# Kernel tuning notes

Measured on AMD Instinct MI355X. Metric: run time of the kernel, lower is better.

Reference implementation:

```python
import math
import jax
import jax.numpy as jnp
from jax import lax
import numpy as np

D_MODEL = 2048
BATCH = 4
SEQ = 2048
DEPTH = 2

CTX_LEN = 256
GRID_W = 64
EPS = 1e-6
N_BRANCH = 3

POOL_WINDOWS = (2, 4, 8, 16)
POOL_WIDTH = D_MODEL // 2
POOL_GROUP = POOL_WIDTH // len(POOL_WINDOWS)

DIFF_HEADS = 8
DIFF_HEAD_DIM = 64
DIFF_VDIM = 2 * DIFF_HEAD_DIM
DIFF_WIDTH = DIFF_HEADS * DIFF_VDIM
ROPE_THETA = 10000.0
Q_BLOCK = 128

GLA_HEADS = 4
GLA_DV = D_MODEL // 2 // GLA_HEADS
GLA_DK = GLA_DV // 2
GLA_KW = GLA_HEADS * GLA_DK
GLA_VW = GLA_HEADS * GLA_DV
GLA_RANK = 16
GLA_NORMALIZER = 16.0
GLA_CHUNK = 64

IN_SIZES = (POOL_WIDTH, POOL_WIDTH,
            DIFF_WIDTH, DIFF_WIDTH, DIFF_WIDTH, DIFF_WIDTH,
            GLA_KW, GLA_KW, GLA_VW, GLA_VW,
            GLA_RANK, GLA_RANK,
            N_BRANCH * D_MODEL)
D_IN = sum(IN_SIZES)


def split_in(z):
    idx = np.cumsum(IN_SIZES)[:-1].tolist()
    return jnp.split(z, idx, axis=-1)


def rms_norm(x, gain):
    xf = x.astype(jnp.float32)
    y = xf * lax.rsqrt(jnp.mean(xf * xf, axis=-1, keepdims=True) + EPS)
    return (y * gain.astype(jnp.float32)).astype(x.dtype)


def axial_rope(rows, cols):
    n_freq = DIFF_HEAD_DIM // 4
    inv = ROPE_THETA ** (-jnp.arange(n_freq, dtype=jnp.float32) / n_freq)
    ang = jnp.concatenate([rows.astype(jnp.float32)[:, None] * inv,
                           cols.astype(jnp.float32)[:, None] * inv], axis=-1)
    return jnp.cos(ang), jnp.sin(ang)


def apply_rope(t, cos, sin):
    half = DIFF_HEAD_DIM // 2
    tf = t.astype(jnp.float32)
    t1, t2 = tf[..., :half], tf[..., half:]
    cs = cos[None, :, None, None, :]
    sn = sin[None, :, None, None, :]
    return jnp.concatenate([t1 * cs - t2 * sn, t2 * cs + t1 * sn], axis=-1).astype(t.dtype)


def pool_mix(u, w_grp, scale):
    B, L, _ = u.shape
    uf = u.astype(jnp.float32)
    cs = jnp.concatenate([jnp.zeros_like(uf[:, :1]), jnp.cumsum(uf, axis=1)], axis=1)
    t = jnp.arange(L)
    groups = []
    for gi, w in enumerate(POOL_WINDOWS):
        sl = slice(gi * POOL_GROUP, (gi + 1) * POOL_GROUP)
        hi = jnp.clip(t + w // 2, 0, L)
        lo = jnp.clip(t - w // 2, 0, L)
        cnt = (hi - lo).astype(jnp.float32)[None, :, None]
        mean = (cs[:, hi, sl] - cs[:, lo, sl]) / cnt
        groups.append(mean - uf[:, :, sl])
    d = jnp.stack(groups, axis=2)
    y = jnp.einsum('blgc,gcd->blgd', d, w_grp.astype(jnp.float32)).reshape(B, L, POOL_WIDTH)
    return (y * scale.astype(jnp.float32)).astype(u.dtype)


def diff_attend(q, k, v, lam):
    s = jnp.einsum('bqhjd,bkhjd->bhjqk', q, k).astype(jnp.float32) * DIFF_HEAD_DIM ** -0.5
    p = jax.nn.softmax(s, axis=-1)
    a = p[:, :, 0] - lam * p[:, :, 1]
    return jnp.einsum('bhqk,bkhe->bqhe', a.astype(v.dtype), v)


def diff_post(o, subln, lambda_init):
    B, L = o.shape[:2]
    return (rms_norm(o, subln) * (1.0 - lambda_init)).reshape(B, L, DIFF_WIDTH)


def gla_log_decay(lr, w2, b):
    return jax.nn.log_sigmoid((lr @ w2 + b).astype(jnp.float32)) / GLA_NORMALIZER


def gla_chunk_scan(q, k, v, g, s0):
    B, L, H, _ = q.shape
    n = L // GLA_CHUNK
    C = GLA_CHUNK

    def chunks(t):
        return jnp.moveaxis(t.reshape(B, n, C, H, t.shape[-1]), 1, 0)

    lower = jnp.tril(jnp.ones((C, C), dtype=bool))[None, :, :, None, None]

    def step(s, inp):
        qc, kc, vc, gc = inp
        b = jnp.cumsum(gc, axis=1)
        o = jnp.einsum('bthk,bhkv->bthv', qc * jnp.exp(b), s)
        rel = jnp.exp(jnp.where(lower, b[:, :, None] - b[:, None], -jnp.inf))
        att = jnp.einsum('bthk,btshk,bshk->bhts', qc, rel, kc)
        o = o + jnp.einsum('bhts,bshv->bthv', att, vc)
        b_last = b[:, -1]
        s = s * jnp.exp(b_last)[..., None] + jnp.einsum(
            'bshk,bshv->bhkv', kc * jnp.exp(b_last[:, None] - b), vc)
        return s, o

    s, o = lax.scan(step, s0, (chunks(q), chunks(k), chunks(v), chunks(g)))
    return jnp.moveaxis(o, 0, 1).reshape(B, L, H, v.shape[-1]), s


def gla_final_state(k, v, g):
    b = jnp.cumsum(g, axis=1)
    return jnp.einsum('blhk,blhv->bhkv', k * jnp.exp(b[:, -1:] - b), v)


def gla_post(o, gain, gate):
    B, L = o.shape[:2]
    return rms_norm(o, gain).reshape(B, L, GLA_VW).astype(gate.dtype) * jax.nn.silu(gate)


def flip(t):
    return jnp.flip(t, axis=1)


def merge_branches(pool_o, diff_o, gla_o, mg, wbp, wbd, wbg, w_out):
    gp, gd, gg = jnp.split(jax.nn.sigmoid(mg), N_BRANCH, axis=-1)
    y = gp * (pool_o @ wbp) + gd * (diff_o @ wbd) + gg * (gla_o @ wbg)
    return y @ w_out


def hybrid_layer(x, ctx, c, c_ctx, cos, sin, norm_g, w_ada, b_ada, w_in, pool_w, pool_scale,
                 q_norm, k_norm, lam_q1, lam_k1, lam_q2, lam_k2, subln,
                 wgf, bgf, wgb, bgb, gla_norm, wbp, wbd, wbg, w_out,
                 lambda_init, need_ctx_out):
    B, L, _ = x.shape
    Lc = ctx.shape[1]
    shift, scale, gate = jnp.split(jax.nn.silu(c) @ w_ada + b_ada, 3, axis=-1)
    shift_c, scale_c, gate_c = jnp.split(jax.nn.silu(c_ctx) @ w_ada + b_ada, 3, axis=-1)
    h = rms_norm(x, norm_g) * (1.0 + scale[:, None]) + shift[:, None]
    hc = rms_norm(ctx, norm_g) * (1.0 + scale_c) + shift_c
    (pu, pg, dq, dk, dv, dg, gq, gk, gv, gg, glf, glb, mg) = split_in(h @ w_in)
    (pu_c, pg_c, dq_c, dk_c, dv_c, dg_c, gq_c, gk_c, gv_c, gg_c, glf_c, glb_c, mg_c) = split_in(hc @ w_in)

    pool_l = pool_mix(pu, pool_w, pool_scale) * jax.nn.silu(pg)

    def qk_heads(t, gain):
        return rms_norm(t.reshape(t.shape[0], t.shape[1], DIFF_HEADS, 2, DIFF_HEAD_DIM), gain)

    lam = (jnp.exp(jnp.sum(lam_q1.astype(jnp.float32) * lam_k1.astype(jnp.float32)))
           - jnp.exp(jnp.sum(lam_q2.astype(jnp.float32) * lam_k2.astype(jnp.float32)))
           + lambda_init)
    q_l = apply_rope(qk_heads(dq, q_norm), cos, sin)
    k_l = apply_rope(qk_heads(dk, k_norm), cos, sin)
    v_l = dv.reshape(B, L, DIFF_HEADS, DIFF_VDIM)
    k_c = qk_heads(dk_c, k_norm)
    v_c = dv_c.reshape(B, Lc, DIFF_HEADS, DIFF_VDIM)
    k_all = jnp.concatenate([k_c, k_l], axis=1)
    v_all = jnp.concatenate([v_c, v_l], axis=1)
    nb = L // Q_BLOCK
    qb = jnp.swapaxes(q_l.reshape(B, nb, Q_BLOCK, DIFF_HEADS, 2, DIFF_HEAD_DIM), 0, 1)
    o_l = lax.map(lambda qq: diff_attend(qq, k_all, v_all, lam), qb)
    o_l = jnp.swapaxes(o_l, 0, 1).reshape(B, L, DIFF_HEADS, DIFF_VDIM)
    diff_l = diff_post(o_l, subln, lambda_init) * jax.nn.silu(dg)

    def gla_inputs(tq, tk, tv, tlf, tlb):
        n = tq.shape[1]
        q_ = (tq.astype(jnp.float32) * GLA_DK ** -0.5).reshape(B, n, GLA_HEADS, GLA_DK)
        k_ = tk.astype(jnp.float32).reshape(B, n, GLA_HEADS, GLA_DK)
        v_ = tv.astype(jnp.float32).reshape(B, n, GLA_HEADS, GLA_DV)
        gf_ = gla_log_decay(tlf, wgf, bgf).reshape(B, n, GLA_HEADS, GLA_DK)
        gb_ = gla_log_decay(tlb, wgb, bgb).reshape(B, n, GLA_HEADS, GLA_DK)
        return q_, k_, v_, gf_, gb_

    ql, kl, vl, gfl, gbl = gla_inputs(gq, gk, gv, glf, glb)
    qc, kc, vc, gfc, gbc = gla_inputs(gq_c, gk_c, gv_c, glf_c, glb_c)
    s0 = jnp.zeros((B, GLA_HEADS, GLA_DK, GLA_DV), jnp.float32)
    if need_ctx_out:
        oc_f, s_f = gla_chunk_scan(qc, kc, vc, gfc, s0)
        oc_b, s_b = gla_chunk_scan(flip(qc), flip(kc), flip(vc), flip(gbc), s0)
        gla_c = gla_post(oc_f + flip(oc_b), gla_norm, gg_c)
    else:
        s_f = gla_final_state(kc, vc, gfc)
        s_b = gla_final_state(flip(kc), flip(vc), flip(gbc))
    ol_f, _ = gla_chunk_scan(ql, kl, vl, gfl, s_f)
    ol_b, _ = gla_chunk_scan(flip(ql), flip(kl), flip(vl), flip(gbl), s_b)
    gla_l = gla_post(ol_f + flip(ol_b), gla_norm, gg)

    x_new = x + gate[:, None] * merge_branches(pool_l, diff_l, gla_l, mg, wbp, wbd, wbg, w_out)
    if need_ctx_out:
        pool_c = pool_mix(pu_c, pool_w, pool_scale) * jax.nn.silu(pg_c)
        q_c = qk_heads(dq_c, q_norm)
        o_c = diff_attend(q_c, k_c, v_c, lam)
        diff_c = diff_post(o_c, subln, lambda_init) * jax.nn.silu(dg_c)
        ctx_new = ctx + gate_c * merge_branches(pool_c, diff_c, gla_c, mg_c, wbp, wbd, wbg, w_out)
    else:
        ctx_new = ctx
    return x_new, ctx_new


def setup_inputs(seed: int = 0) -> dict:
    key = jax.random.key(seed)
    ks = jax.random.split(key, 32)
    D = D_MODEL
    NL = DEPTH

    def nrm(k, shape, s):
        return jax.random.normal(k, shape, jnp.float32) * s

    return {
        "x": nrm(ks[0], (BATCH, SEQ, D), 1.0),
        "c": nrm(ks[1], (BATCH, D), 1.0),
        "ctx": nrm(ks[2], (BATCH, CTX_LEN, D), 1.0),
        "c_ctx": nrm(ks[3], (D,), 1.0),
        "norm_g": 1.0 + nrm(ks[4], (NL, D), 0.02),
        "w_ada": nrm(ks[5], (NL, D, 3 * D), 0.5 * D ** -0.5),
        "b_ada": nrm(ks[6], (NL, 3 * D), 0.01),
        "w_in": nrm(ks[7], (NL, D, D_IN), D ** -0.5),
        "pool_w": nrm(ks[8], (NL, len(POOL_WINDOWS), POOL_GROUP, POOL_GROUP), POOL_GROUP ** -0.5),
        "pool_scale": 1.0 + nrm(ks[9], (NL, POOL_WIDTH), 0.02),
        "diff_q_norm": 1.0 + nrm(ks[10], (NL, DIFF_HEAD_DIM), 0.02),
        "diff_k_norm": 1.0 + nrm(ks[11], (NL, DIFF_HEAD_DIM), 0.02),
        "diff_lam_q1": nrm(ks[12], (NL, DIFF_HEAD_DIM), 0.1),
        "diff_lam_k1": nrm(ks[13], (NL, DIFF_HEAD_DIM), 0.1),
        "diff_lam_q2": nrm(ks[14], (NL, DIFF_HEAD_DIM), 0.1),
        "diff_lam_k2": nrm(ks[15], (NL, DIFF_HEAD_DIM), 0.1),
        "diff_subln": 1.0 + nrm(ks[16], (NL, DIFF_VDIM), 0.02),
        "gla_w_gate_f": nrm(ks[17], (NL, GLA_RANK, GLA_KW), GLA_RANK ** -0.5),
        "gla_b_gate_f": nrm(ks[18], (NL, GLA_KW), 0.01),
        "gla_w_gate_b": nrm(ks[19], (NL, GLA_RANK, GLA_KW), GLA_RANK ** -0.5),
        "gla_b_gate_b": nrm(ks[20], (NL, GLA_KW), 0.01),
        "gla_norm": 1.0 + nrm(ks[21], (NL, GLA_DV), 0.02),
        "w_branch_pool": nrm(ks[22], (NL, POOL_WIDTH, D), POOL_WIDTH ** -0.5),
        "w_branch_diff": nrm(ks[23], (NL, DIFF_WIDTH, D), DIFF_WIDTH ** -0.5),
        "w_branch_gla": nrm(ks[24], (NL, GLA_VW, D), GLA_VW ** -0.5),
        "w_out": nrm(ks[25], (NL, D, D), D ** -0.5),
    }


def reference(x, c, ctx, c_ctx, norm_g, w_ada, b_ada, w_in, pool_w, pool_scale,
              diff_q_norm, diff_k_norm, diff_lam_q1, diff_lam_k1, diff_lam_q2, diff_lam_k2,
              diff_subln, gla_w_gate_f, gla_b_gate_f, gla_w_gate_b, gla_b_gate_b, gla_norm,
              w_branch_pool, w_branch_diff, w_branch_gla, w_out):
    L = x.shape[1]
# ... rest of the reference not shown
```

## Files before the change

### kernel.hip

```cpp
#include <hip/hip_runtime.h>
#include <hip/hip_cooperative_groups.h>
#include <cstdio>
#include <cstdint>
namespace cg = cooperative_groups;

#ifndef MK_N_LAUNCHES
#define MK_N_LAUNCHES 1
#endif

#define LAS __attribute__((address_space(3)))
typedef unsigned short bf16_t;
typedef short bf16x8 __attribute__((ext_vector_type(8)));
typedef float f32x4 __attribute__((ext_vector_type(4)));
typedef float f32x16 __attribute__((ext_vector_type(16)));
typedef unsigned u32x4 __attribute__((ext_vector_type(4)));
typedef unsigned u32x2 __attribute__((ext_vector_type(2)));

constexpr int DM = 2048, NB = 4, SEQ = 2048, LC = 256, ML = NB * SEQ, MC = NB * LC, MT = ML + MC;
constexpr int DIN = 15392, NZ = 15616;
constexpr int ZC_PU = 0, ZC_PG = 1024, ZC_DQ = 2048, ZC_DK = 3072, ZC_DV = 4096, ZC_DG = 5120, ZC_GQ = 6144, ZC_GK = 6656, ZC_GV = 7168, ZC_GG = 8192, ZC_LR = 9216, ZC_MG = 9472;
constexpr int LK = LC + SEQ;
constexpr float EPS = 1e-6f, LOG2E = 1.4426950408889634f;
constexpr int NPH = 15;

constexpr size_t SZ_WIN = (size_t)NZ * DM * 2, SZ_WB = (size_t)3 * DM * 1024 * 2, SZ_WOUT = (size_t)DM * DM * 2, SZ_POOLT = (size_t)4 * 256 * 256 * 2;
constexpr size_t OFF_WIN = 0;
constexpr size_t OFF_WB = OFF_WIN + 2 * SZ_WIN;
constexpr size_t OFF_WOUT = OFF_WB + 2 * SZ_WB;
constexpr size_t OFF_POOLT = OFF_WOUT + 2 * SZ_WOUT;
constexpr size_t OFF_MOD = OFF_POOLT + 2 * SZ_POOLT;
constexpr size_t OFF_SCAL = OFF_MOD + (size_t)2 * 5 * 6144 * 4;
constexpr size_t OFF_H = OFF_SCAL + 256;
constexpr size_t OFF_Z = OFF_H + (size_t)MT * DM * 2;
constexpr size_t OFF_QN = OFF_Z + (size_t)MT * NZ * 2;
constexpr size_t OFF_QNC = OFF_QN + (size_t)ML * 1024 * 2;
constexpr size_t OFF_KN = OFF_QNC + (size_t)MC * 1024 * 2;
constexpr size_t OFF_VT = OFF_KN + (size_t)MT * 1024 * 2;
constexpr size_t SZ_G = (size_t)MT * 512 * 2;
constexpr size_t OFF_GQ = OFF_VT + (size_t)MT * 1024 * 2;
constexpr size_t OFF_GK = OFF_GQ + 2 * SZ_G;
constexpr size_t OFF_GH = OFF_GK + 2 * SZ_G;
constexpr size_t OFF_DEC = OFF_GH + 2 * SZ_G;
constexpr size_t OFF_OF = OFF_DEC + (size_t)2 * 144 * 512 * 4;
constexpr size_t OFF_DPOOL = OFF_OF + 2 * (size_t)MT * 1024 * 2;
constexpr size_t OFF_POOLO = OFF_DPOOL + (size_t)MT * 1024 * 2;
constexpr size_t OFF_DIFFO = OFF_POOLO + (size_t)MT * 1024 * 2;
constexpr size_t OFF_GLAO = OFF_DIFFO + (size_t)MT * 1024 * 2;
constexpr size_t OFF_YACC = OFF_GLAO + (size_t)MT * 1024 * 2;
constexpr size_t OFF_X1 = OFF_YACC + (size_t)MT * DM * 4;
constexpr size_t OFF_PGATE = OFF_X1 + (size_t)MT * DM * 4;
constexpr size_t OFF_BAR = OFF_PGATE + (size_t)MT * 1024 * 2;
constexpr size_t BAR_BYTES = 16384;
constexpr size_t OFF_GVT = OFF_BAR + BAR_BYTES;
constexpr size_t WS_END = OFF_GVT + (size_t)MT * 1024 * 2;

constexpr int LDS_BYTES = 135168;

#define BID opaque_s((int)blockIdx.x)
__device__ __forceinline__ unsigned char* opaque_ptr(unsigned char* p) { asm volatile("" : "+s"(p)); return p; }
__device__ __forceinline__ int opaque_s(int v) { asm volatile("" : "+s"(v)); return v; }
__device__ __forceinline__ int opaque_tid() { int t = threadIdx.x; asm volatile("" : "+v"(t)); return t; }
typedef float f32x2_t __attribute__((ext_vector_type(2))); typedef __bf16 bf16x2_t __attribute__((ext_vector_type(2)));
__device__ __forceinline__ unsigned cvt_pk_bf16(float lo, float hi) { f32x2_t v = {lo, hi}; bf16x2_t b = __builtin_convertvector(v, bf16x2_t); return __builtin_bit_cast(unsigned, b); }
__device__ __forceinline__ bf16_t f2bf(float f) { return (bf16_t)(cvt_pk_bf16(f, 0.f) & 0xffffu); }
__device__ __forceinline__ float bf2f(bf16_t v) { return __builtin_bit_cast(float, (unsigned)v << 16); }
__device__ __forceinline__ float bflo(unsigned u) { return __builtin_bit_cast(float, u << 16); }
__device__ __forceinline__ float bfhi(unsigned u) { return __builtin_bit_cast(float, u & 0xffff0000u); }
__device__ __forceinline__ float silu_f(float x) { return x / (1.f + __expf(-x)); }
__device__ __forceinline__ float sigmoid_f(float x) { return 1.f / (1.f + __expf(-x)); }
__device__ __forceinline__ float logsig_f(float a) { return fminf(a, 0.f) - log1pf(__expf(-fabsf(a))); }
__device__ __forceinline__ float wave_sum(float v) {
#pragma unroll
    for (int o = 1; o < 64; o <<= 1) v += __shfl_xor(v, o);
    return v;
}
__device__ __forceinline__ float wave_max(float v) {
#pragma unroll
    for (int o = 1; o < 64; o <<= 1) v = fmaxf(v, __shfl_xor(v, o));
    return v;
}
__device__ __forceinline__ void unpack8(u32x4 w, float* f) { f[0] = bflo(w.x); f[1] = bfhi(w.x); f[2] = bflo(w.y); f[3] = bfhi(w.y); f[4] = bflo(w.z); f[5] = bfhi(w.z); f[6] = bflo(w.w); f[7] = bfhi(w.w); }

namespace pg8 {
constexpr int BM = 256, BK = 64, HALF = 128, HTB = HALF * BK * 2, STAGE_BYTES = 8 * HTB, NXCD = 8, WGM = 8;
__host__ __device__ __forceinline__ int lds_byte(int r, int c) { const int st = (r >> 4) * 2 + (c >> 5), rr = r & 15, cc = c & 31, ob = rr * 64 + cc * 2; return st * 1024 + (ob ^ (((ob >> 9) & 1) << 5)); }
__host__ __device__ __forceinline__ void stage_rc(int b, int& R, int& C) { const int st = b / 1024, sb = b % 1024, swz = sb ^ (((sb >> 9) & 1) << 5); R = (st >> 1) * 16 + swz / 64; C = (st & 1) * 32 + (swz % 64) / 2; }
__host__ __device__ __forceinline__ int perm32(int rho) { const int n = rho >> 4, i = rho & 15; return 8 * (i >> 2) + 4 * n + (i & 3); }

struct Unit { int pm, pn; };
struct Gemm { const bf16_t* A; const bf16_t* Bt; int M, N, K; int lda, ldb; int a_pn_off; };

struct StaticOrder {
    int nM, nN, nwg, G, c;
    __host__ __device__ void init(int M, int N, int G_, int c_) { nM = M / BM; nN = N / BM; nwg = nM * nN; G = G_; c = c_; }
    __host__ __device__ bool next(int i, Unit& u) const {
        const long L = (long)i * G + c; if (L >= nwg) return false;
        int wgid = (int)L; { const int q = nwg / NXCD, r = nwg % NXCD, xcd = wgid % NXCD, off = wgid / NXCD; wgid = (xcd < r ? xcd * (q + 1) : r * (q + 1) + (xcd - r) * q) + off; }
        const int nig = WGM * nN, gid = wgid / nig, fm = gid * WGM, gsz = (nM - fm) < WGM ? (nM - fm) : WGM;
        u.pm = fm + ((wgid % nig) % gsz); u.pn = (wgid % nig) / gsz; return true;
    }
    __device__ __forceinline__ void a_ready(const Unit&) const {}
    __device__ __forceinline__ void done(const Unit&) const {}
};

struct EpiBf16 {
    static constexpr bool PERM = true, AFTER_DRAIN = false;
    bf16_t* O; int ldc;
    __device__ __forceinline__ void operator()(const f32x4 (&acc)[2][2][4][2], const Unit& u, int wr, int wc, int fr, int fq) const {
        const int row0 = u.pm * BM + wr * 64 + fr, col0 = u.pn * BM + wc * 32 + 8 * fq;
#pragma unroll
        for (int ai = 0; ai < 2; ++ai)
#pragma unroll
            for (int m = 0; m < 4; ++m) { bf16_t* rowp = O + (size_t)(row0 + ai * HALF + m * 16) * ldc + col0;
#pragma unroll
                for (int bj = 0; bj < 2; ++bj) { const f32x4 v0 = acc[ai][bj][m][0], v1 = acc[ai][bj][m][1];
                    u32x4 w; w.x = cvt_pk_bf16(v0[0], v0[1]); w.y = cvt_pk_bf16(v0[2], v0[3]); w.z = cvt_pk_bf16(v1[0], v1[1]); w.w = cvt_pk_bf16(v1[2], v1[3]);
                    *(u32x4*)(rowp + bj * HALF) = w; } }
    }
};

template <class Epi, class Sched, bool ALIGN_EPI = false, bool SP2 = false>
__device__ __forceinline__ void gemm_phase(LAS unsigned char* lds, const Gemm g, const Sched& S, const Epi& E) {
    const int tid = opaque_tid(), wid = __builtin_amdgcn_readfirstlane(tid >> 6), lane = tid & 63, wr = wid >> 2, wc = wid & 3, fr = lane & 15, fq = lane >> 4;
    const int K = opaque_s(g.K), nt = K / BK;
    unsigned voffA[2], voffB[2];
#pragma unroll
    for (int i = 0; i < 2; ++i) { int R, C; stage_rc(tid * 16 + i * 8192, R, C); const int Rb = Epi::PERM ? ((R & ~31) + perm32(R & 31)) : R;
        voffA[i] = (unsigned)(R * g.lda + C) * 2u; voffB[i] = (unsigned)(Rb * g.ldb + C) * 2u; }
    const size_t kstep = (size_t)(BK * 2);
    const size_t hstepA = (size_t)HALF * g.lda * 2, hstepB = (size_t)HALF * g.ldb * 2;
    const size_t tstepA = 2 * hstepA, tstepB = 2 * hstepB;
    const size_t pnA = (size_t)g.a_pn_off * 2;
    const unsigned ldsw = (unsigned)wid * 1024u;
    const int aoff = lds_byte(wr * 64 + fr, fq * 8), boff = lds_byte(wc * 32 + fr, fq * 8);
#define PG8_SA(b, h) (((b) * 2 + (h)) * HTB)
#define PG8_SB(b, h) ((4 + (b) * 2 + (h)) * HTB)
#define PG8_STAGE(bufoff, gbase, voff) do { _Pragma("unroll") for (int _i = 0; _i < 2; ++_i) \
        __builtin_amdgcn_global_load_lds((const unsigned*)((const char*)(gbase) + (voff)[_i]), (LAS unsigned*)(lds + (bufoff) + ldsw + _i * 8192), 16, 0, 0); } while (0)
#define PG8_LDA(dst, b, h) do { _Pragma("unroll") for (int m = 0; m < 4; ++m) _Pragma("unroll") for (int k = 0; k < 2; ++k) dst[m][k] = *(const LAS bf16x8*)(lds + PG8_SA(b, h) + aoff + m * 2048 + k * 1024); } while (0)
#define PG8_LDB(dst, b, h) do { _Pragma("unroll") for (int n = 0; n < 2; ++n) _Pragma("unroll") for (int k = 0; k < 2; ++k) dst[n][k] = *(const LAS bf16x8*)(lds + PG8_SB(b, h) + boff + n * 2048 + k * 1024); } while (0)
#define PG8_MMA(ai, bj, At, Bt) do { __builtin_amdgcn_s_setprio(1); _Pragma("unroll") for (int m = 0; m < 4; ++m) _Pragma("unroll") for (int n = 0; n < 2; ++n) _Pragma("unroll") for (int k = 0; k < 2; ++k) \
        acc[ai][bj][m][n] = __builtin_amdgcn_mfma_f32_16x16x32_bf16(Bt[n][k], At[m][k], acc[ai][bj][m][n], 0, 0, 0); __builtin_amdgcn_s_setprio(0); } while (0)
#define PG8_WAIT_V(n) asm volatile("s_waitcnt vmcnt(" #n ")" ::: "memory")
#define PG8_WAIT_L(n) asm volatile("s_waitcnt lgkmcnt(" #n ")" ::: "memory")
#define PG8_BAR __builtin_amdgcn_s_barrier()
#define PG8_SCHED __builtin_amdgcn_sched_barrier(0)
    Unit cur, nxt; int ui = 0;
    if (!S.next(0, cur)) return;
    f32x4 acc[2][2][4][2];
#pragma unroll
    for (int a = 0; a < 2; ++a)
#pragma unroll
        for (int b = 0; b < 2; ++b)
#pragma unroll
            for (int m = 0; m < 4; ++m)
#pragma unroll
                for (int n = 0; n < 2; ++n) acc[a][b][m][n] = (f32x4){0.f, 0.f, 0.f, 0.f};
    bf16x8 At[4][2], B0[2][2], B1[2][2];
    const char* cA = (const char*)g.A + (size_t)cur.pm * tstepA + (size_t)cur.pn * pnA; const char* cB = (const char*)g.Bt + (size_t)cur.pn * tstepB;
    S.a_ready(cur);
    if constexpr (SP2) {
        PG8_STAGE(PG8_SB(0, 0), cB, voffB); PG8_STAGE(PG8_SB(0, 1), cB + hstepB, voffB); PG8_STAGE(PG8_SA(0, 0), cA, voffA); PG8_STAGE(PG8_SA(0, 1), cA + hstepA, voffA);
        if (wr == 1) PG8_BAR;
        PG8_WAIT_V(2); PG8_BAR;
        PG8_STAGE(PG8_SB(1, 0), cB + kstep, voffB); PG8_STAGE(PG8_SA(1, 0), cA + kstep, voffA); PG8_STAGE(PG8_SB(1, 1), cB + hstepB + kstep, voffB);
        PG8_WAIT_V(6); PG8_BAR;
    } else {
        PG8_STAGE(PG8_SB(0, 0), cB, voffB); PG8_STAGE(PG8_SA(0, 0), cA, voffA); PG8_STAGE(PG8_SB(0, 1), cB + hstepB, voffB); PG8_STAGE(PG8_SA(0, 1), cA + hstepA, voffA);
        if (wr == 1) PG8_BAR;
        PG8_WAIT_V(4); PG8_BAR;
        PG8_STAGE(PG8_SB(1, 0), cB + kstep, voffB); PG8_STAGE(PG8_SA(1, 0), cA + kstep, voffA); PG8_STAGE(PG8_SB(1, 1), cB + hstepB + kstep, voffB);
        PG8_WAIT_V(6); PG8_BAR;
    }
    for (;;) {
        const bool has_next = S.next(ui + 1, nxt);
        const char* nA = has_next ? (const char*)g.A + (size_t)nxt.pm * tstepA + (size_t)nxt.pn * pnA : cA; const char* nB = has_next ? (const char*)g.Bt + (size_t)nxt.pn * tstepB : cB;
        for (int t = 0; t < nt; t += 2) {
            const bool last = (t == nt - 2);
            const char* a1 = cA + (size_t)(t + 1) * kstep;
            const char* a2 = last ? nA : cA + (size_t)(t + 2) * kstep; const char* b2 = last ? nB : cB + (size_t)(t + 2) * kstep;
            const char* a3 = a2 + kstep; const char* b3 = b2 + kstep;
            if (last && has_next) S.a_ready(nxt);
            if constexpr (SP2) {
            PG8_LDB(B0, 0, 0); PG8_LDB(B1, 0, 1); PG8_SCHED; PG8_LDA(At, 0, 0); PG8_STAGE(PG8_SA(1, 1), a1 + hstepA, voffA);
            PG8_WAIT_V(8); PG8_WAIT_L(0); PG8_BAR; PG8_MMA(0, 0, At, B0); PG8_MMA(0, 1, At, B1); PG8_BAR; PG8_SCHED;
            PG8_LDA(At, 0, 1); PG8_STAGE(PG8_SB(0, 0), b2, voffB); PG8_STAGE(PG8_SB(0, 1), b2 + hstepB, voffB); PG8_STAGE(PG8_SA(0, 0), a2, voffA);
            PG8_WAIT_V(8); PG8_WAIT_L(0); PG8_BAR; PG8_MMA(1, 0, At, B0); PG8_MMA(1, 1, At, B1); PG8_BAR; PG8_SCHED;
            PG8_LDB(B0, 1, 0); PG8_LDB(B1, 1, 1); PG8_SCHED; PG8_LDA(At, 1, 0); PG8_STAGE(PG8_SA(0, 1), a2 + hstepA, voffA);
            PG8_WAIT_V(8); PG8_WAIT_L(0); PG8_BAR; PG8_MMA(0, 0, At, B0); PG8_MMA(0, 1, At, B1); PG8_BAR; PG8_SCHED;
            PG8_LDA(At, 1, 1); PG8_STAGE(PG8_SB(1, 0), b3, voffB); PG8_STAGE(PG8_SB(1, 1), b3 + hstepB, voffB); PG8_STAGE(PG8_SA(1, 0), a3, voffA);
            PG8_WAIT_V(8); PG8_WAIT_L(0); PG8_BAR; PG8_MMA(1, 0, At, B0); PG8_MMA(1, 1, At, B1); PG8_BAR; PG8_SCHED;
            } else {
            PG8_LDB(B0, 0, 0); PG8_SCHED; PG8_LDA(At, 0, 0); PG8_STAGE(PG8_SA(1, 1), a1 + hstepA, voffA);
            PG8_WAIT_L(8); PG8_BAR; PG8_WAIT_L(0); PG8_MMA(0, 0, At, B0); PG8_BAR; PG8_SCHED;
            PG8_LDB(B1, 0, 1); PG8_STAGE(PG8_SB(0, 0), b2, voffB);
            PG8_BAR; PG8_WAIT_L(0); PG8_MMA(0, 1, At, B1); PG8_BAR;
            PG8_LDA(At, 0, 1); PG8_STAGE(PG8_SA(0, 0), a2, voffA);
            PG8_BAR; PG8_WAIT_L(0); PG8_MMA(1, 0, At, B0); PG8_BAR; PG8_SCHED;
            PG8_STAGE(PG8_SB(0, 1), b2 + hstepB, voffB);
            PG8_WAIT_V(6); PG8_BAR; PG8_MMA(1, 1, At, B1); PG8_BAR;
            PG8_LDB(B0, 1, 0); PG8_SCHED; PG8_LDA(At, 1, 0); PG8_STAGE(PG8_SA(0, 1), a2 + hstepA, voffA);
            PG8_WAIT_L(8); PG8_BAR; PG8_WAIT_L(0); PG8_MMA(0, 0, At, B0); PG8_BAR; PG8_SCHED;
            PG8_LDB(B1, 1, 1); PG8_STAGE(PG8_SB(1, 0), b3, voffB);
            PG8_BAR; PG8_WAIT_L(0); PG8_MMA(0, 1, At, B1); PG8_BAR;
            PG8_LDA(At, 1, 1); PG8_STAGE(PG8_SA(1, 0), a3, voffA);
            PG8_BAR; PG8_WAIT_L(0); PG8_MMA(1, 0, At, B0); PG8_BAR; PG8_SCHED;
            PG8_STAGE(PG8_SB(1, 1), b3 + hstepB, voffB);
            PG8_WAIT_V(6); PG8_BAR; PG8_MMA(1, 1, At, B1); PG8_BAR;
            }
        }
        if constexpr (ALIGN_EPI) { if (wr == 0) PG8_BAR; }
        E(acc, cur, wr, wc, fr, fq); S.done(cur);
        if (!has_next) break;
#pragma unroll
        for (int a = 0; a < 2; ++a)
#pragma unroll
            for (int b = 0; b < 2; ++b)
#pragma unroll
                for (int m = 0; m < 4; ++m)
#pragma unroll
                    for (int n = 0; n < 2; ++n) acc[a][b][m][n] = (f32x4){0.f, 0.f, 0.f, 0.f};
        cur = nxt; cA = nA; cB = nB; ++ui;
        if constexpr (ALIGN_EPI) { if (wr == 1) PG8_BAR; }
    }
    PG8_WAIT_V(0);
    if constexpr (!ALIGN_EPI) { if (wr == 0) PG8_BAR; }
    PG8_BAR;
#undef PG8_SA
#undef PG8_SB
#undef PG8_STAGE
#undef PG8_LDA
#undef PG8_LDB
#undef PG8_MMA
#undef PG8_WAIT_V
#undef PG8_WAIT_L
#undef PG8_BAR
#undef PG8_SCHED
}

struct EpiPool {
    static constexpr bool PERM = true, AFTER_DRAIN = false;
    bf16_t* O; const bf16_t* pgate;
    __device__ __forceinline__ void operator()(const f32x4 (&acc)[2][2][4][2], const Unit& u, int wr, int wc, int fr, int fq) const {
        const int row0 = u.pm * BM + wr * 64 + fr, col0 = u.pn * BM + wc * 32 + 8 * fq;
#pragma unroll
        for (int ai = 0; ai < 2; ++ai)
#pragma unroll
            for (int m = 0; m < 4; ++m)
#pragma unroll
                for (int bj = 0; bj < 2; ++bj) {
                    const int row = row0 + ai * HALF + m * 16, col = col0 + bj * HALF;
                    const u32x4 gz = *(const u32x4*)(pgate + (size_t)row * 1024 + col);
                    const f32x4 v0 = acc[ai][bj][m][0], v1 = acc[ai][bj][m][1];
                    u32x4 w;
                    w.x = cvt_pk_bf16(v0[0] * bflo(gz.x), v0[1] * bfhi(gz.x));
                    w.y = cvt_pk_bf16(v0[2] * bflo(gz.y), v0[3] * bfhi(gz.y));
                    w.z = cvt_pk_bf16(v1[0] * bflo(gz.z), v1[1] * bfhi(gz.z));
                    w.w = cvt_pk_bf16(v1[2] * bflo(gz.w), v1[3] * bfhi(gz.w));
                    *(u32x4*)(O + (size_t)row * 1024 + col) = w;
                    __builtin_amdgcn_sched_barrier(0);
                }
    }
};
template <int PASS> struct EpiMerge {
    static constexpr bool PERM = true, AFTER_DRAIN = false;
    float* yacc; bf16_t* y; const bf16_t* zg;
    __device__ __forceinline__ void operator()(const f32x4 (&acc)[2][2][4][2], const Unit& u, int wr, int wc, int fr, int fq) const {
        const int row0 = u.pm * BM + wr * 64 + fr, col0 = u.pn * BM + wc * 32 + 8 * fq;
#pragma unroll
        for (int ai = 0; ai < 2; ++ai)
#pragma unroll
            for (int m = 0; m < 4; ++m)
#pragma unroll
                for (int bj = 0; bj < 2; ++bj) {
                    const int row = row0 + ai * HALF + m * 16, col = col0 + bj * HALF;
                    float gz[8]; unpack8(*(const u32x4*)(zg + (size_t)row * NZ + col), gz);
                    const f32x4 v0 = acc[ai][bj][m][0], v1 = acc[ai][bj][m][1];
                    f32x4 r0, r1;
#pragma unroll
                    for (int e = 0; e < 4; ++e) { r0[e] = v0[e] * sigmoid_f(gz[e]); r1[e] = v1[e] * sigmoid_f(gz[4 + e]); }
                    float* yp = yacc + (size_t)row * DM + col;
                    if (PASS >= 1) { r0 += *(const f32x4*)yp; r1 += *(const f32x4*)(yp + 4); }
                    if (PASS <= 1) { *(f32x4*)yp = r0; *(f32x4*)(yp + 4) = r1; }
                    else { u32x4 w; w.x = cvt_pk_bf16(r0[0], r0[1]); w.y = cvt_pk_bf16(r0[2], r0[3]); w.z = cvt_pk_bf16(r1[0], r1[1]); w.w = cvt_pk_bf16(r1[2], r1[3]);
                        *(u32x4*)(y + (size_t)row * DM + col) = w; }
                    __builtin_amdgcn_sched_barrier(0);
                }
    }
};
struct EpiOut {
    static constexpr bool PERM = true, AFTER_DRAIN = false;
    const float* xlat; const float* xctx; float* xnew; const float* mod;
    __device__ __forceinline__ void operator()(const f32x4 (&acc)[2][2][4][2], const Unit& u, int wr, int wc, int fr, int fq) const {
        const int row0 = u.pm * BM + wr * 64 + fr, col0 = u.pn * BM + wc * 32 + 8 * fq;
        const int tile_row = u.pm * BM; const int mr = tile_row < ML ? tile_row / SEQ : 4;
        const float* xo = tile_row < ML ? xlat : (xctx - (size_t)ML * DM);
        const float* gm = mod + mr * 6144 + 4096;
#pragma unroll
        for (int ai = 0; ai < 2; ++ai)
#pragma unroll
            for (int m = 0; m < 4; ++m)
#pragma unroll
                for (int bj = 0; bj < 2; ++bj) {
                    const int row = row0 + ai * HALF + m * 16, col = col0 + bj * HALF;
                    const f32x4 g0 = *(const f32x4*)(gm + col), g1 = *(const f32x4*)(gm + col + 4);
                    const float* xp = xo + (size_t)row * DM + col;
                    const f32x4 r0 = *(const f32x4*)xp + g0 * acc[ai][bj][m][0], r1 = *(const f32x4*)(xp + 4) + g1 * acc[ai][bj][m][1];
                    float* op = xnew + (size_t)row * DM + col;
                    *(f32x4*)op = r0; *(f32x4*)(op + 4) = r1;
                    __builtin_amdgcn_sched_barrier(0);
                }
    }
};
}

struct Args { const float* in[26]; float* out; unsigned char* ws; int ph_lo, ph_hi; };
enum { I_X = 0, I_C, I_CTX, I_CCTX, I_NORMG, I_WADA, I_BADA, I_WIN, I_POOLW, I_POOLS, I_QNORM, I_KNORM, I_LQ1, I_LK1, I_LQ2, I_LK2, I_SUBLN, I_WGF, I_BGF, I_WGB, I_BGB, I_GLAN, I_WBP, I_WBD, I_WBG, I_WOUT };

__device__ __forceinline__ const float* inp(int i) { const float* const volatile __attribute__((address_space(4)))* kp = (const float* const volatile __attribute__((address_space(4)))*)__builtin_amdgcn_kernarg_segment_ptr(); return kp[i]; }
__device__ __forceinline__ float* arg_out() { float* const volatile __attribute__((address_space(4)))* kp = (float* const volatile __attribute__((address_space(4)))*)__builtin_amdgcn_kernarg_segment_ptr(); return kp[26]; }
__device__ __forceinline__ void transpose_item(const float* W, int K, int N, bf16_t* WT, int row_off, LAS float* scr, int kb, int nb, int lane) {
    const int k0 = 64 * kb, n0 = 32 * nb;
    float tv[32];
#pragma unroll
    for (int i = 0; i < 32; ++i) { const int kk = 2 * i + (lane >> 5); tv[i] = __builtin_nontemporal_load(W + (size_t)(k0 + kk) * N + n0 + (lane & 31)); }
#pragma unroll
    for (int i = 0; i < 32; ++i) { const int kk = 2 * i + (lane >> 5); scr[kk * 33 + (lane & 31)] = tv[i]; }
    asm volatile("s_waitcnt lgkmcnt(0)" ::: "memory");
    const int c = lane & 7;
#pragma unroll
    for (int j = 0; j < 4; ++j) { const int n = (lane >> 3) + 8 * j; const LAS float* s = scr + (8 * c) * 33 + n;
        u32x4 o; o.x = cvt_pk_bf16(s[0 * 33], s[1 * 33]); o.y = cvt_pk_bf16(s[2 * 33], s[3 * 33]); o.z = cvt_pk_bf16(s[4 * 33], s[5 * 33]); o.w = cvt_pk_bf16(s[6 * 33], s[7 * 33]);
        *(u32x4*)(WT + (size_t)(row_off + n0 + n) * K + k0 + 8 * c) = o; }
    asm volatile("s_waitcnt lgkmcnt(0)" ::: "memory");
}

__device__ __forceinline__ void phase_p0(const Args& a, LAS unsigned char* lds) {
    const int tid = opaque_tid(), lane = tid & 63, wave = __builtin_amdgcn_readfirstlane(tid >> 6), G = opaque_s(gridDim.x);
    unsigned char* ws = opaque_ptr(a.ws);
    {
        LAS float* sc = (LAS float*)(lds + 69632);
        LAS float* part = (LAS float*)(lds + 69632 + 40960);
        if (BID < 192) {
            for (int i = tid; i < 5 * 2048; i += 512) { const int r = i >> 11, k = i & 2047; const float v = r < 4 ? inp(I_C)[r * 2048 + k] : inp(I_CCTX)[k]; sc[i] = silu_f(v); }
            __syncthreads();
        }
        for (int it = BID; it < 192; it += G) {
            const int l = it / 96, cgp = it % 96, col = cgp * 64 + lane;
            const float* W = inp(I_WADA) + (size_t)l * 2048 * 6144 + col;
            float acc[5] = {0.f, 0.f, 0.f, 0.f, 0.f};
#pragma unroll 32
            for (int kk = 0; kk < 256; ++kk) { const int k = wave * 256 + kk; const float wv = __builtin_nontemporal_load(W + (size_t)k * 6144);
#pragma unroll
                for (int r = 0; r < 5; ++r) acc[r] += sc[r * 2048 + k] * wv; }
#pragma unroll
            for (int r = 0; r < 5; ++r) part[(wave * 5 + r) * 64 + lane] = acc[r];
            __syncthreads();
            if (tid < 320) { const int r = tid >> 6, ln = tid & 63; float s = inp(I_BADA)[l * 6144 + cgp * 64 + ln];
#pragma unroll
                for (int w = 0; w < 8; ++w) s += part[(w * 5 + r) * 64 + ln];
                ((float*)(ws + OFF_MOD))[(l * 5 + r) * 6144 + cgp * 64 + ln] = s; }
            __syncthreads();
        }
    }
    if (BID == G - 1 && wave == 0) {
        for (int l = 0; l < 2; ++l) {
            const float s1 = wave_sum(inp(I_LQ1)[l * 64 + lane] * inp(I_LK1)[l * 64 + lane]);
            const float s2 = wave_sum(inp(I_LQ2)[l * 64 + lane] * inp(I_LK2)[l * 64 + lane]);
// ... 459 lines not shown

__device__ __forceinline__ XcdBarrier xcd_barrier_post(unsigned* bar, volatile LAS unsigned* st) {
    XcdBarrier b; b.bar = bar; b.x = xb_xcc_id(); b.st = st;
    if (threadIdx.x == 0) (void)xb_add(&bar[XB_XCNT(b.x)], 1u);
    return b;
}
__device__ __forceinline__ void xcd_barrier_complete(unsigned* bar, unsigned x, unsigned& nloc, unsigned& nx) {
    const unsigned G = gridDim.x * gridDim.y * gridDim.z;
    unsigned sum, cnt, mine, sp = 0u;
    for (;;) {
        sum = 0u; cnt = 0u; mine = 0u;
#pragma unroll
        for (unsigned j = 0; j < 16; ++j) { const unsigned c = xb_ld(&bar[XB_XCNT(j)]); sum += c; cnt += (c > 0u) ? 1u : 0u; mine = (j == x) ? c : mine; }
        if (sum == G) break;
        __builtin_amdgcn_s_sleep(1);
        if ((++sp & 255u) == 0u) { if (xb_ld(&bar[XB_TMO])) break; if (sp > XB_SPIN_CAP) { atomicAdd(&bar[XB_TMO], 1u); break; } }
    }
    nloc = mine > 0u ? mine : 1u; nx = cnt > 0u ? cnt : 1u;
}

__device__ __forceinline__ void xcd_barrier(const XcdBarrier& b) {
    asm volatile("s_waitcnt vmcnt(0)" ::: "memory");
    __syncthreads();
    if (threadIdx.x == 0) {
        unsigned* bar = b.bar;
        __builtin_amdgcn_s_waitcnt(0);
        unsigned nloc = b.st[0], nx = b.st[1];
        if (nloc == 0u) { xcd_barrier_complete(bar, b.x, nloc, nx); b.st[0] = nloc; b.st[1] = nx; }
        const unsigned old = xb_add(&bar[XB_XSUB(b.x)], 1u);
        const unsigned gen = old / nloc;
        if (old + 1u == (gen + 1u) * nloc) {
            __builtin_amdgcn_fence(__ATOMIC_RELEASE, "agent");
            asm volatile("s_waitcnt vmcnt(0)" ::: "memory");
            const unsigned og = xb_add(&bar[XB_TOP], 1u);
            const unsigned tg = og / nx;
            if (og + 1u == (tg + 1u) * nx) xb_add(&bar[XB_TOPGEN], 1u);
            else XB_SPIN(xb_ld(&bar[XB_TOPGEN]) == tg, bar);
            __builtin_amdgcn_fence(__ATOMIC_ACQUIRE, "agent");
            xb_add(&bar[XB_XGEN(b.x)], 1u);
            asm volatile("s_waitcnt vmcnt(0)" ::: "memory");
        } else {
            XB_SPIN(xb_ld(&bar[XB_XGEN(b.x)]) == gen, bar);
            __builtin_amdgcn_fence(__ATOMIC_ACQUIRE, "agent");
            asm volatile("s_waitcnt vmcnt(0)" ::: "memory");
        }
    }
    __syncthreads();
}

__global__ void __launch_bounds__(512, 2) hybrid_fwd(Args a) {
    extern __shared__ __attribute__((aligned(16))) unsigned char smem[];
    LAS unsigned char* lds = (LAS unsigned char*)smem;
    cg::grid_group grid = cg::this_grid();
    volatile LAS unsigned* bst = (volatile LAS unsigned*)(lds + 131072 + 512);
    if (threadIdx.x < 2) bst[threadIdx.x] = 0u;
    __syncthreads();
    const XcdBarrier xbar = xcd_barrier_post((unsigned*)(a.ws + OFF_BAR), bst);
#ifndef REPEAT_K
#define REPEAT_K -1
#endif
    for (int ph2 = 2 * a.ph_lo; ph2 < 2 * a.ph_hi; ++ph2) {
        const int ph = ph2 >> 1;
        if (ph2 & 1) { if (REPEAT_K < 0) continue; if (!((ph == 0 && REPEAT_K == 7) || (ph > 0 && (ph - 1) % 7 == REPEAT_K))) continue; }
        else if (ph > a.ph_lo) { if (ph == a.ph_lo + 1) grid.sync(); else xcd_barrier(xbar); }
        unsigned char* ws = opaque_ptr(a.ws);
        const int G = opaque_s(gridDim.x);
#ifndef KMASK
#define KMASK 0xff
#endif
        if (ph == 0) { if (KMASK & 128) phase_p0(a, lds); continue; }
        const int l = (ph - 1) / 7, k = (ph - 1) % 7;
        const int Mout = (l == 0) ? MT : ML;
        if (k == 0) { if (KMASK & 1) phase_norm(a, l); }
        else if (k == 1) { if (KMASK & 2) {
            pg8::Gemm g{(const bf16_t*)(ws + OFF_H), (const bf16_t*)(ws + OFF_WIN + (size_t)l * SZ_WIN), MT, NZ, DM, DM, DM, 0};
            pg8::StaticOrder S; S.init(MT, NZ, G, BID);
            pg8::EpiBf16 E{(bf16_t*)(ws + OFF_Z), NZ};
            pg8::gemm_phase<pg8::EpiBf16, pg8::StaticOrder, true, true>(lds, g, S, E);
        } }
        else if (k == 2) { if (KMASK & 4) phase_prep(a, l, lds); }
        else if (k == 3) { if (KMASK & 8) phase_mix(a, l, lds); }
        else if (k == 4) { if (KMASK & 16) phase_post(a, l); }
        else if (k == 5) { if (KMASK & 32) {
            pg8::StaticOrder S; S.init(Mout, DM, G, BID);
            const bf16_t* zg = (const bf16_t*)(ws + OFF_Z) + ZC_MG;
            float* yacc = (float*)(ws + OFF_YACC); bf16_t* y = (bf16_t*)(ws + OFF_H);
            const bf16_t* wb = (const bf16_t*)(ws + OFF_WB + (size_t)l * SZ_WB);
            { pg8::Gemm g{(const bf16_t*)(ws + OFF_POOLO), wb, Mout, DM, 1024, 1024, 1024, 0}; pg8::EpiMerge<0> E{yacc, y, zg};
              pg8::gemm_phase<pg8::EpiMerge<0>, pg8::StaticOrder, true, true>(lds, g, S, E); }
            { pg8::Gemm g{(const bf16_t*)(ws + OFF_DIFFO), wb + (size_t)DM * 1024, Mout, DM, 1024, 1024, 1024, 0}; pg8::EpiMerge<1> E{yacc, y, zg + 2048};
              pg8::gemm_phase<pg8::EpiMerge<1>, pg8::StaticOrder, true, true>(lds, g, S, E); }
            { pg8::Gemm g{(const bf16_t*)(ws + OFF_GLAO), wb + (size_t)2 * DM * 1024, Mout, DM, 1024, 1024, 1024, 0}; pg8::EpiMerge<2> E{yacc, y, zg + 4096};
              pg8::gemm_phase<pg8::EpiMerge<2>, pg8::StaticOrder, true, true>(lds, g, S, E); }
        } }
        else if (KMASK & 64) {
            pg8::Gemm g{(const bf16_t*)(ws + OFF_H), (const bf16_t*)(ws + OFF_WOUT + (size_t)l * SZ_WOUT), Mout, DM, DM, DM, DM, 0};
            pg8::StaticOrder S; S.init(Mout, DM, G, BID);
            pg8::EpiOut E{l == 0 ? inp(I_X) : (const float*)(ws + OFF_X1), l == 0 ? inp(I_CTX) : (const float*)(ws + OFF_X1) + (size_t)ML * DM,
                          l == 0 ? (float*)(ws + OFF_X1) : arg_out(), (const float*)(ws + OFF_MOD) + (size_t)l * 5 * 6144};
            pg8::gemm_phase<pg8::EpiOut, pg8::StaticOrder, true, true>(lds, g, S, E);
        }
    }
}

extern "C" void kernel_launch(void* const* d_in, const int* in_sizes, int n_in, void* d_out, int out_size, void* d_ws, size_t ws_size, hipStream_t stream) {
    static int grid = 0;
    if (grid == 0) {
        if (n_in != 26 || out_size != ML * DM || ws_size < WS_END) { fprintf(stderr, "kernel_launch: expected 26 inputs, out %d, ws >= %zu; got n_in %d out %d ws %zu\n", ML * DM, (size_t)WS_END, n_in, out_size, ws_size); grid = -1; return; }
        int dev = 0, cus = 0, per_cu = 0;
        if (hipGetDevice(&dev) != hipSuccess || hipDeviceGetAttribute(&cus, hipDeviceAttributeMultiprocessorCount, dev) != hipSuccess) { grid = -1; return; }
        if (hipFuncSetAttribute((const void*)hybrid_fwd, hipFuncAttributeMaxDynamicSharedMemorySize, LDS_BYTES) != hipSuccess) { fprintf(stderr, "kernel_launch: hipFuncSetAttribute failed\n"); grid = -1; return; }
        if (hipOccupancyMaxActiveBlocksPerMultiprocessor(&per_cu, (const void*)hybrid_fwd, 512, LDS_BYTES) != hipSuccess || per_cu < 1) { fprintf(stderr, "kernel_launch: occupancy query says %d blocks per CU\n", per_cu); (void)hipGetLastError(); grid = -1; return; }
        grid = cus;
    }
    if (grid < 0) return;
    if (hipMemsetAsync((char*)d_ws + OFF_BAR, 0, BAR_BYTES, stream) != hipSuccess) { fprintf(stderr, "kernel_launch: memset of the barrier words failed\n"); return; }
    Args a{};
    for (int i = 0; i < 26; ++i) a.in[i] = (const float*)d_in[i];
    a.out = (float*)d_out; a.ws = (unsigned char*)d_ws;
    const int nl = MK_N_LAUNCHES;
    for (int li = 0; li < nl; ++li) {
        a.ph_lo = (nl == 1) ? 0 : li; a.ph_hi = (nl == 1) ? NPH : li + 1;
        void* args[] = {&a};
        const hipError_t e = hipLaunchCooperativeKernel((const void*)hybrid_fwd, dim3(grid), dim3(512), args, LDS_BYTES, stream);
        if (e != hipSuccess) { fprintf(stderr, "kernel_launch: cooperative launch %d failed: %s (grid %d)\n", li, hipGetErrorString(e), grid); break; }
    }
}
```

Measured before the change: 2.742 ms.

## Fuse three branch projection GEMMs into one segmented K-accumulation in registers

The three branch projections (pool, diff, gla) ran as separate GEMM passes, each reading and writing an fp32 accumulation buffer in global memory before the merge. They now run as one scheduled GEMM. Each output tile iterates over three K segments with different A/B pointers and keeps the accumulator in registers between them. The sigmoid gate weights are applied by rescaling the accumulator with gate ratios between segments, which removes the fp32 yacc traffic and two extra phase passes. The cost is extra exp/divide work in the epilogue and a different rounding order for the gate algebra.

```diff
diff --git a/kernel.hip b/kernel.hip
--- a/kernel.hip
+++ b/kernel.hip
@@ -87,8 +87,8 @@
 __host__ __device__ __forceinline__ void stage_rc(int b, int& R, int& C) { const int st = b / 1024, sb = b % 1024, swz = sb ^ (((sb >> 9) & 1) << 5); R = (st >> 1) * 16 + swz / 64; C = (st & 1) * 32 + (swz % 64) / 2; }
 __host__ __device__ __forceinline__ int perm32(int rho) { const int n = rho >> 4, i = rho & 15; return 8 * (i >> 2) + 4 * n + (i & 3); }
 
-struct Unit { int pm, pn; };
-struct Gemm { const bf16_t* A; const bf16_t* Bt; int M, N, K; int lda, ldb; int a_pn_off; };
+struct Unit { int pm, pn, seg; };
+struct Gemm { const bf16_t* A; const bf16_t* Bt; int M, N, K; int lda, ldb; int a_pn_off; const bf16_t* A1; const bf16_t* A2; const bf16_t* B1; const bf16_t* B2; };
 
 struct StaticOrder {
     int nM, nN, nwg, G, c;
@@ -97,12 +97,18 @@
         const long L = (long)i * G + c; if (L >= nwg) return false;
         int wgid = (int)L; { const int q = nwg / NXCD, r = nwg % NXCD, xcd = wgid % NXCD, off = wgid / NXCD; wgid = (xcd < r ? xcd * (q + 1) : r * (q + 1) + (xcd - r) * q) + off; }
         const int nig = WGM * nN, gid = wgid / nig, fm = gid * WGM, gsz = (nM - fm) < WGM ? (nM - fm) : WGM;
-        u.pm = fm + ((wgid % nig) % gsz); u.pn = (wgid % nig) / gsz; return true;
+        u.pm = fm + ((wgid % nig) % gsz); u.pn = (wgid % nig) / gsz; u.seg = 0; return true;
     }
     __device__ __forceinline__ void a_ready(const Unit&) const {}
     __device__ __forceinline__ void done(const Unit&) const {}
 };
 
+struct SegOrder3 {
+    StaticOrder base;
+    __host__ __device__ bool next(int i, Unit& u) const { const int q = i / 3; if (!base.next(q, u)) return false; u.seg = i - 3 * q; return true; }
+    __device__ __forceinline__ void a_ready(const Unit&) const {}
+    __device__ __forceinline__ void done(const Unit&) const {}
+};
 struct EpiBf16 {
     static constexpr bool PERM = true, AFTER_DRAIN = false;
     bf16_t* O; int ldc;
@@ -119,7 +125,7 @@
     }
 };
 
-template <class Epi, class Sched, bool ALIGN_EPI = false, bool SP2 = false>
+template <class Epi, class Sched, bool ALIGN_EPI = false, bool SP2 = false, int NSEG = 1>
 __device__ __forceinline__ void gemm_phase(LAS unsigned char* lds, const Gemm g, const Sched& S, const Epi& E) {
     const int tid = opaque_tid(), wid = __builtin_amdgcn_readfirstlane(tid >> 6), lane = tid & 63, wr = wid >> 2, wc = wid & 3, fr = lane & 15, fq = lane >> 4;
     const int K = opaque_s(g.K), nt = K / BK;
@@ -157,7 +163,9 @@
 #pragma unroll
                 for (int n = 0; n < 2; ++n) acc[a][b][m][n] = (f32x4){0.f, 0.f, 0.f, 0.f};
     bf16x8 At[4][2], B0[2][2], B1[2][2];
-    const char* cA = (const char*)g.A + (size_t)cur.pm * tstepA + (size_t)cur.pn * pnA; const char* cB = (const char*)g.Bt + (size_t)cur.pn * tstepB;
+#define PG8_ASEG(u) ((const char*)(NSEG == 1 || (u).seg == 0 ? g.A : ((u).seg == 1 ? g.A1 : g.A2)))
+#define PG8_BSEG(u) ((const char*)(NSEG == 1 || (u).seg == 0 ? g.Bt : ((u).seg == 1 ? g.B1 : g.B2)))
+    const char* cA = PG8_ASEG(cur) + (size_t)cur.pm * tstepA + (size_t)cur.pn * pnA; const char* cB = PG8_BSEG(cur) + (size_t)cur.pn * tstepB;
     S.a_ready(cur);
     if constexpr (SP2) {
         PG8_STAGE(PG8_SB(0, 0), cB, voffB); PG8_STAGE(PG8_SB(0, 1), cB + hstepB, voffB); PG8_STAGE(PG8_SA(0, 0), cA, voffA); PG8_STAGE(PG8_SA(0, 1), cA + hstepA, voffA);
@@ -174,7 +182,7 @@
     }
     for (;;) {
         const bool has_next = S.next(ui + 1, nxt);
-        const char* nA = has_next ? (const char*)g.A + (size_t)nxt.pm * tstepA + (size_t)nxt.pn * pnA : cA; const char* nB = has_next ? (const char*)g.Bt + (size_t)nxt.pn * tstepB : cB;
+        const char* nA = has_next ? PG8_ASEG(nxt) + (size_t)nxt.pm * tstepA + (size_t)nxt.pn * pnA : cA; const char* nB = has_next ? PG8_BSEG(nxt) + (size_t)nxt.pn * tstepB : cB;
         for (int t = 0; t < nt; t += 2) {
             const bool last = (t == nt - 2);
             const char* a1 = cA + (size_t)(t + 1) * kstep;
@@ -212,6 +220,7 @@
         if constexpr (ALIGN_EPI) { if (wr == 0) PG8_BAR; }
         E(acc, cur, wr, wc, fr, fq); S.done(cur);
         if (!has_next) break;
+        if (NSEG == 1 || cur.seg == NSEG - 1)
 #pragma unroll
         for (int a = 0; a < 2; ++a)
 #pragma unroll
@@ -226,6 +235,8 @@
     PG8_WAIT_V(0);
     if constexpr (!ALIGN_EPI) { if (wr == 0) PG8_BAR; }
     PG8_BAR;
+#undef PG8_ASEG
+#undef PG8_BSEG
 #undef PG8_SA
 #undef PG8_SB
 #undef PG8_STAGE
@@ -284,6 +295,36 @@
                     if (PASS <= 1) { *(f32x4*)yp = r0; *(f32x4*)(yp + 4) = r1; }
                     else { u32x4 w; w.x = cvt_pk_bf16(r0[0], r0[1]); w.y = cvt_pk_bf16(r0[2], r0[3]); w.z = cvt_pk_bf16(r1[0], r1[1]); w.w = cvt_pk_bf16(r1[2], r1[3]);
                         *(u32x4*)(y + (size_t)row * DM + col) = w; }
+                    __builtin_amdgcn_sched_barrier(0);
+                }
+    }
+};
+struct EpiMerge3 {
+    static constexpr bool PERM = true, AFTER_DRAIN = false;
+    bf16_t* y; const bf16_t* zg;
+    __device__ __forceinline__ void operator()(f32x4 (&acc)[2][2][4][2], const Unit& u, int wr, int wc, int fr, int fq) const {
+        const int row0 = u.pm * BM + wr * 64 + fr, col0 = u.pn * BM + wc * 32 + 8 * fq;
+#pragma unroll
+        for (int ai = 0; ai < 2; ++ai)
+#pragma unroll
+            for (int m = 0; m < 4; ++m)
+#pragma unroll
+                for (int bj = 0; bj < 2; ++bj) {
+                    const int row = row0 + ai * HALF + m * 16, col = col0 + bj * HALF;
+                    const bf16_t* zp = zg + (size_t)row * NZ + col + u.seg * 2048;
+                    float ga[8]; unpack8(*(const u32x4*)zp, ga);
+                    if (u.seg < 2) {
+                        float gb[8]; unpack8(*(const u32x4*)(zp + 2048), gb);
+#pragma unroll
+                        for (int e = 0; e < 8; ++e) { const float ea = __expf(-fminf(fmaxf(ga[e], -30.f), 30.f)), eb = __expf(-fminf(fmaxf(gb[e], -30.f), 30.f));
+                            const float ratio = (1.f + eb) / (1.f + ea); acc[ai][bj][m][e >> 2][e & 3] *= ratio; }
+                    } else {
+                        float r[8];
+#pragma unroll
+                        for (int e = 0; e < 8; ++e) r[e] = acc[ai][bj][m][e >> 2][e & 3] / (1.f + __expf(-fminf(fmaxf(ga[e], -30.f), 30.f)));
+                        u32x4 w; w.x = cvt_pk_bf16(r[0], r[1]); w.y = cvt_pk_bf16(r[2], r[3]); w.z = cvt_pk_bf16(r[4], r[5]); w.w = cvt_pk_bf16(r[6], r[7]);
+                        *(u32x4*)(y + (size_t)row * DM + col) = w;
+                    }
                     __builtin_amdgcn_sched_barrier(0);
                 }
     }
@@ -909,16 +950,12 @@
         else if (k == 3) { if (KMASK & 8) phase_mix(a, l, lds); }
         else if (k == 4) { if (KMASK & 16) phase_post(a, l); }
         else if (k == 5) { if (KMASK & 32) {
-            pg8::StaticOrder S; S.init(Mout, DM, G, BID);
-            const bf16_t* zg = (const bf16_t*)(ws + OFF_Z) + ZC_MG;
-            float* yacc = (float*)(ws + OFF_YACC); bf16_t* y = (bf16_t*)(ws + OFF_H);
+            pg8::SegOrder3 S; S.base.init(Mout, DM, G, BID);
             const bf16_t* wb = (const bf16_t*)(ws + OFF_WB + (size_t)l * SZ_WB);
-            { pg8::Gemm g{(const bf16_t*)(ws + OFF_POOLO), wb, Mout, DM, 1024, 1024, 1024, 0}; pg8::EpiMerge<0> E{yacc, y, zg};
-              pg8::gemm_phase<pg8::EpiMerge<0>, pg8::StaticOrder, true, true>(lds, g, S, E); }
-            { pg8::Gemm g{(const bf16_t*)(ws + OFF_DIFFO), wb + (size_t)DM * 1024, Mout, DM, 1024, 1024, 1024, 0}; pg8::EpiMerge<1> E{yacc, y, zg + 2048};
-              pg8::gemm_phase<pg8::EpiMerge<1>, pg8::StaticOrder, true, true>(lds, g, S, E); }
-            { pg8::Gemm g{(const bf16_t*)(ws + OFF_GLAO), wb + (size_t)2 * DM * 1024, Mout, DM, 1024, 1024, 1024, 0}; pg8::EpiMerge<2> E{yacc, y, zg + 4096};
-              pg8::gemm_phase<pg8::EpiMerge<2>, pg8::StaticOrder, true, true>(lds, g, S, E); }
+            pg8::Gemm g{(const bf16_t*)(ws + OFF_POOLO), wb, Mout, DM, 1024, 1024, 1024, 0,
+                        (const bf16_t*)(ws + OFF_DIFFO), (const bf16_t*)(ws + OFF_GLAO), wb + (size_t)DM * 1024, wb + (size_t)2 * DM * 1024};
+            pg8::EpiMerge3 E{(bf16_t*)(ws + OFF_H), (const bf16_t*)(ws + OFF_Z) + ZC_MG};
+            pg8::gemm_phase<pg8::EpiMerge3, pg8::SegOrder3, true, true, 3>(lds, g, S, E);
         } }
         else if (KMASK & 64) {
             pg8::Gemm g{(const bf16_t*)(ws + OFF_H), (const bf16_t*)(ws + OFF_WOUT + (size_t)l * SZ_WOUT), Mout, DM, DM, DM, DM, 0};
```

After: 2.631 ms. 4.0% less time.
